# Performance work log

Measured on AMD Instinct MI355X. Metric: run time of the kernel, lower is better.

The kernel has to match this reference:

```python
import math
import jax, jax.numpy as jnp
from jax import lax

D_MODEL = 2048
BATCH = 4
SEQ = 2048
DEPTH = 4
DEC_BATCH = 128
DEC_SEQ = 1

N_AB = (DEPTH + 1) // 2
N_C = DEPTH // 2
D_A = D_MODEL // 2
GS_A = 16
G_A = D_A // GS_A
N_A = 64
D_B = D_MODEL // 2
K_B = 128
H_B = D_B // K_B
V_B = D_B // H_B
D_IN_AB = D_A + 4 * D_B
CHUNK_B = 64
D_RNN = (D_MODEL * 4 // 3) // 256 * 256
NB_C = 16
BS_C = D_RNN // NB_C
CONV_W = 4
LRU_C = 8.0
D_FF = (D_MODEL * 8 // 3) // 128 * 128
N_MOD = 9
EPS = 1e-6


def rmsnorm(x, w):
    xf = x.astype(jnp.float32)
    y = xf * lax.rsqrt(jnp.mean(xf * xf, axis=-1, keepdims=True) + EPS)
    return (y * w.astype(jnp.float32)).astype(x.dtype)


def modulate(h, shift, scale):
    return h * (1.0 + scale) + shift


def swiglu(h, w_gu, w_d):
    gate, up = jnp.split(h @ w_gu, 2, axis=-1)
    return (jax.nn.silu(gate) * up) @ w_d


def cmul(ar, ai, br, bi):
    return ar * br - ai * bi, ar * bi + ai * br


def complex_linear_scan(ar, ai, br, bi):
    def combine(e1, e2):
        a1r, a1i, b1r, b1i = e1
        a2r, a2i, b2r, b2i = e2
        nar, nai = cmul(a2r, a2i, a1r, a1i)
        tr, ti = cmul(a2r, a2i, b1r, b1i)
        return nar, nai, tr + b2r, ti + b2i
    return lax.associative_scan(combine, (ar, ai, br, bi), axis=1)


def real_linear_scan(a, b):
    def combine(e1, e2):
        a1, b1 = e1
        a2, b2 = e2
        return a1 * a2, a2 * b1 + b2
    return lax.associative_scan(combine, (a, b), axis=1)[1]


def s5_mixer(u, h0_re, h0_im, lam_re, lam_im, b_re, b_im, c_re, c_im, d_skip, log_step, w_glu, b_glu):
    f32 = jnp.float32
    Bsz, L, _ = u.shape
    uf = u.astype(f32).reshape(Bsz, L, G_A, GS_A)
    step = jnp.exp(log_step.astype(f32))[:, None]
    lr, li = lam_re.astype(f32), lam_im.astype(f32)
    mag = jnp.exp(lr * step)
    abar_r, abar_i = mag * jnp.cos(li * step), mag * jnp.sin(li * step)
    den = lr * lr + li * li
    pr, pim = abar_r - 1.0, abar_i
    zr = (pr * lr + pim * li) / den
    zi = (pim * lr - pr * li) / den
    bbr, bbi = cmul(zr[..., None], zi[..., None], b_re.astype(f32), b_im.astype(f32))
    xr = jnp.einsum("blgk,gnk->blgn", uf, bbr)
    xi = jnp.einsum("blgk,gnk->blgn", uf, bbi)
    ir, ii = cmul(abar_r, abar_i, h0_re.astype(f32), h0_im.astype(f32))
    xr = xr.at[:, 0].add(ir)
    xi = xi.at[:, 0].add(ii)
    ar = jnp.broadcast_to(abar_r, xr.shape)
    ai = jnp.broadcast_to(abar_i, xr.shape)
    _, _, hr, hi = complex_linear_scan(ar, ai, xr, xi)
    y = (jnp.einsum("blgn,gkn->blgk", hr, c_re.astype(f32))
         - jnp.einsum("blgn,gkn->blgk", hi, c_im.astype(f32)))
    y = y.reshape(Bsz, L, D_A) + d_skip.astype(f32) * u.astype(f32)
    y = jax.nn.gelu(y).astype(u.dtype)
    out = y * jax.nn.sigmoid(y @ w_glu + b_glu)
    return out, hr[:, -1].astype(h0_re.dtype), hi[:, -1].astype(h0_im.dtype)


def hgrn2_mixer(q, fz, iv, g, s0, lb, gnorm_w):
    f32 = jnp.float32
    Bsz, L, _ = q.shape
    lbf = lb.astype(f32)
    log_f = jnp.logaddexp(jnp.log(lbf), jnp.log1p(-lbf) + jax.nn.log_sigmoid(fz.astype(f32)))
    k = -jnp.expm1(log_f)
    C = min(CHUNK_B, L)
    n_chunks = -(-L // C)
    pad = n_chunks * C - L

    def to_chunks(t):
        t = jnp.pad(t.astype(f32), ((0, 0), (0, pad), (0, 0)))
        return t.reshape(Bsz, n_chunks, C, H_B, -1).transpose(1, 0, 3, 2, 4)

    qc, kc, vc, gc = to_chunks(q), to_chunks(k), to_chunks(iv), to_chunks(log_f)
    causal = jnp.tril(jnp.ones((C, C), dtype=bool))[:, :, None]

    def chunk_step(S, inp):
        qb, kb, vb, lfb = inp
        G = jnp.cumsum(lfb, axis=2)
        diff = G[:, :, :, None, :] - G[:, :, None, :, :]
        decay = jnp.exp(jnp.where(causal, diff, -jnp.inf))
        scores = jnp.einsum("bhtk,bhsk,bhtsk->bhts", qb, kb, decay)
        o = (jnp.einsum("bhts,bhsv->bhtv", scores, vb)
             + jnp.einsum("bhtk,bhkv->bhtv", qb * jnp.exp(G), S))
        G_last = G[:, :, -1:, :]
        S_new = (jnp.exp(G_last[:, :, 0, :, None]) * S
                 + jnp.einsum("bhsk,bhsv->bhkv", kb * jnp.exp(G_last - G), vb))
        return S_new, o

    S_fin, o = lax.scan(chunk_step, s0.astype(f32), (qc, kc, vc, gc))
    o = o.transpose(1, 0, 3, 2, 4).reshape(Bsz, n_chunks * C, H_B, V_B)[:, :L]
    o = o * lax.rsqrt(jnp.mean(o * o, axis=-1, keepdims=True) + EPS) * gnorm_w.astype(f32)
    o = o * jax.nn.silu(g.astype(f32).reshape(Bsz, L, H_B, V_B))
    return o.reshape(Bsz, L, D_B).astype(q.dtype), S_fin.astype(s0.dtype)


def block_diag(x, w, b):
    xb = x.reshape(x.shape[0], x.shape[1], NB_C, BS_C)
    return jnp.einsum("blnj,njk->blnk", xb, w).reshape(x.shape) + b


def rglru_block(h, conv_buf, h0, w_in_c, conv_w, conv_b, w_ga, b_ga, w_gx, b_gx, lru_lambda, w_out_c):
    f32 = jnp.float32
    gate_br, xr = jnp.split(h @ w_in_c, 2, axis=-1)
    L = xr.shape[1]
    xp = jnp.concatenate([conv_buf.astype(xr.dtype), xr], axis=1)
    xc = conv_b + xp[:, 0:L] * conv_w[0]
    for j in range(1, CONV_W):
        xc = xc + xp[:, j:j + L] * conv_w[j]
    new_buf = xp[:, L:]
    r = jax.nn.sigmoid(block_diag(xc, w_ga, b_ga).astype(f32))
    ig = jax.nn.sigmoid(block_diag(xc, w_gx, b_gx).astype(f32))
    log_a = LRU_C * r * jax.nn.log_sigmoid(lru_lambda.astype(f32))
    a = jnp.exp(log_a)
    bterm = jnp.sqrt(-jnp.expm1(2.0 * log_a)) * ig * xc.astype(f32)
    bterm = bterm.at[:, 0].add(a[:, 0] * h0.astype(f32))
    hs = real_linear_scan(a, bterm)
    y = (jax.nn.gelu(gate_br.astype(f32)) * hs).astype(h.dtype) @ w_out_c
    return y, new_buf.astype(conv_buf.dtype), hs[:, -1].astype(h0.dtype)


def run_group(x, c, s5_re0, s5_im0, hgrn0, lru0, conv0, P):
    Bsz = x.shape[0]
    lb_all = jnp.cumsum(jax.nn.softmax(P["hg_lb_logits"].astype(jnp.float32), axis=0), axis=0)
    lb_all = lb_all - lb_all[0:1]
    sc = jax.nn.silu(c)
    s5r_l, s5i_l, hg_l, lru_l, conv_l = [], [], [], [], []
    for l in range(DEPTH):
        j = l // 2
        m = (sc @ P["w_ada"][l] + P["b_ada"][l]).reshape(Bsz, N_MOD, 1, D_MODEL)
        h = modulate(rmsnorm(x, P["norm_w"][l, 0]), m[:, 0], m[:, 1])
        x = x + 0.5 * m[:, 2] * swiglu(h, P["w_ffn_gu"][l, 0], P["w_ffn_d"][l, 0])
        h = modulate(rmsnorm(x, P["norm_w"][l, 1]), m[:, 3], m[:, 4])
        if l % 2 == 0:
            z = h @ P["w_in_ab"][j]
            u, q, fz, iv, g = jnp.split(z, [D_A, D_A + D_B, D_A + 2 * D_B, D_A + 3 * D_B], axis=-1)
            ya, s5r, s5i = s5_mixer(u, s5_re0[j], s5_im0[j], P["s5_lam_re"][j], P["s5_lam_im"][j],
                                    P["s5_b_re"][j], P["s5_b_im"][j], P["s5_c_re"][j], P["s5_c_im"][j],
                                    P["s5_d"][j], P["s5_log_step"][j], P["s5_w_glu"][j], P["s5_b_glu"][j])
            yb, hgS = hgrn2_mixer(q, fz, iv, g, hgrn0[j], lb_all[j], P["hg_norm_w"][j])
            mix = jnp.concatenate([ya, yb], axis=-1) @ P["w_out_ab"][j]
            s5r_l.append(s5r)
            s5i_l.append(s5i)
            hg_l.append(hgS)
        else:
            mix, cb, hl = rglru_block(h, conv0[j], lru0[j], P["w_in_c"][j], P["conv_w"][j], P["conv_b"][j],
                                      P["w_gate_a"][j], P["b_gate_a"][j], P["w_gate_x"][j], P["b_gate_x"][j],
                                      P["lru_lambda"][j], P["w_out_c"][j])
            conv_l.append(cb)
            lru_l.append(hl)
        x = x + m[:, 5] * mix
        h = modulate(rmsnorm(x, P["norm_w"][l, 2]), m[:, 6], m[:, 7])
        x = x + 0.5 * m[:, 8] * swiglu(h, P["w_ffn_gu"][l, 1], P["w_ffn_d"][l, 1])
    y = rmsnorm(x, P["final_norm_w"])
    return y, jnp.stack(s5r_l), jnp.stack(s5i_l), jnp.stack(hg_l), jnp.stack(lru_l), jnp.stack(conv_l)


def setup_inputs(seed: int = 0) -> dict:
    key = jax.random.key(seed)
    ks = iter(jax.random.split(key, 64))
    f32 = jnp.float32

    def nrm(shape, scale):
        return jax.random.normal(next(ks), shape, f32) * scale

    n_idx = jnp.arange(N_A, dtype=f32)
    a0 = jax.random.uniform(next(ks), (N_C, D_RNN), f32, 0.9, 0.999)
    p = a0 ** (1.0 / LRU_C)
    return {
        "x_prompt": nrm((BATCH, SEQ, D_MODEL), 1.0),
        "x_sample": nrm((DEC_BATCH, DEC_SEQ, D_MODEL), 1.0),
        "state_s5_re": nrm((N_AB, DEC_BATCH, G_A, N_A), 0.1),
        "state_s5_im": nrm((N_AB, DEC_BATCH, G_A, N_A), 0.1),
        "state_hgrn": nrm((N_AB, DEC_BATCH, H_B, K_B, V_B), 0.5),
        "state_lru": nrm((N_C, DEC_BATCH, D_RNN), 0.5),
        "state_conv": nrm((N_C, DEC_BATCH, CONV_W - 1, D_RNN), 1.0),
        "c_prompt": nrm((BATCH, D_MODEL), 1.0),
        "c_sample": nrm((DEC_BATCH, D_MODEL), 1.0),
        "norm_w": 1.0 + nrm((DEPTH, 3, D_MODEL), 0.02),
        "final_norm_w": 1.0 + nrm((D_MODEL,), 0.02),
        "w_ada": nrm((DEPTH, D_MODEL, N_MOD * D_MODEL), 0.5 * D_MODEL ** -0.5),
        "b_ada": nrm((DEPTH, N_MOD * D_MODEL), 0.02),
        "w_ffn_gu": nrm((DEPTH, 2, D_MODEL, 2 * D_FF), D_MODEL ** -0.5),
        "w_ffn_d": nrm((DEPTH, 2, D_FF, D_MODEL), D_FF ** -0.5),
        "w_in_ab": nrm((N_AB, D_MODEL, D_IN_AB), D_MODEL ** -0.5),
        "s5_lam_re": -0.5 * (1.0 + nrm((N_AB, G_A, N_A), 0.01)),
        "s5_lam_im": math.pi * n_idx + nrm((N_AB, G_A, N_A), 0.01),
        "s5_b_re": nrm((N_AB, G_A, N_A, GS_A), (2 * GS_A) ** -0.5),
        "s5_b_im": nrm((N_AB, G_A, N_A, GS_A), (2 * GS_A) ** -0.5),
        "s5_c_re": nrm((N_AB, G_A, GS_A, N_A), N_A ** -0.5),
        "s5_c_im": nrm((N_AB, G_A, GS_A, N_A), N_A ** -0.5),
        "s5_d": nrm((N_AB, D_A), 0.5),
        "s5_log_step": jax.random.uniform(next(ks), (N_AB, G_A), f32, math.log(1e-3), math.log(1e-1)),
        "s5_w_glu": nrm((N_AB, D_A, D_A), D_A ** -0.5),
        "s5_b_glu": nrm((N_AB, D_A), 0.02),
        "hg_lb_logits": nrm((N_AB, D_B), 0.1),
        "hg_norm_w": 1.0 + nrm((N_AB, V_B), 0.02),
        "w_out_ab": nrm((N_AB, D_A + D_B, D_MODEL), (D_A + D_B) ** -0.5),
# ... rest of the reference not shown
```

## Files before the change

### kernel.hip

```cpp
#include <hip/hip_runtime.h>
#include <cstdio>
#include <cstdint>

namespace pg8 {
#define PG8_LAS __attribute__((address_space(3)))
typedef unsigned short bf16_t;
typedef short bf16x8 __attribute__((ext_vector_type(8)));
typedef float f32x4 __attribute__((ext_vector_type(4)));
typedef unsigned u32x4 __attribute__((ext_vector_type(4)));
constexpr int BM = 256, BK = 64, HALF = 128, HTB = HALF * BK * 2  , STAGE_BYTES = 8 * HTB, NXCD = 8, WGM = 8;

__host__ __device__ __forceinline__ int lds_byte(int r, int c) { const int st = (r >> 4) * 2 + (c >> 5), rr = r & 15, cc = c & 31, ob = rr * 64 + cc * 2; return st * 1024 + (ob ^ (((ob >> 9) & 1) << 5)); }
__host__ __device__ __forceinline__ void stage_rc(int b, int& R, int& C) { const int st = b / 1024, sb = b % 1024, swz = sb ^ (((sb >> 9) & 1) << 5); R = (st >> 1) * 16 + swz / 64; C = (st & 1) * 32 + (swz % 64) / 2; }
__host__ __device__ __forceinline__ int perm32(int rho) { const int n = rho >> 4, i = rho & 15; return 8 * (i >> 2) + 4 * n + (i & 3); }

struct Unit { int pm, pn, ks; };
struct Gemm { const bf16_t* A; const bf16_t* Bt; int lda, ldb, K; };

struct StaticOrder {
    int nM, nN, nwg, G, c;
    __host__ __device__ void init(int nM_, int nN_, int G_, int c_) { nM = nM_; nN = nN_; nwg = nM * nN; G = G_; c = c_; }
    __host__ __device__ bool next(int i, Unit& u) const {
        const long L = (long)i * G + c; if (L >= nwg) return false;
        int wgid = (int)L; { const int q = nwg / NXCD, r = nwg % NXCD, xcd = wgid % NXCD, off = wgid / NXCD; wgid = (xcd < r ? xcd * (q + 1) : r * (q + 1) + (xcd - r) * q) + off; }
// ... 118 lines not shown
        if (!has_next) break;
#pragma unroll
        for (int a = 0; a < 2; ++a)
#pragma unroll
            for (int b = 0; b < 2; ++b)
#pragma unroll
                for (int m = 0; m < 4; ++m)
#pragma unroll
                    for (int n = 0; n < 2; ++n) acc[a][b][m][n] = (f32x4){0.f, 0.f, 0.f, 0.f};
        cur = nxt; cA = nA; cB = nB; ++ui;
        if constexpr (ALIGN_EPI) { if (wr == 1) PG8_BAR; }
    }
    PG8_WAIT_V(0);
    if constexpr (!ALIGN_EPI) { if (wr == 0) PG8_BAR; }
    PG8_BAR;
    if constexpr (Epi::AFTER_DRAIN) { E.fused(acc, cur, wr, wc, fr, fq, lds, wid, lane); S.done(cur); }
#undef PG8_SA
#undef PG8_SB
#undef PG8_STAGE
#undef PG8_LDA
#undef PG8_LDB
#undef PG8_MMA
#undef PG8_WAIT_V
#undef PG8_WAIT_L
#undef PG8_BAR
#undef PG8_SCHED
}
}

using pg8::f32x4; using pg8::u32x4; using pg8::Unit; using pg8::cvt_pk_bf16;
typedef unsigned short bf16;
typedef float f32x2 __attribute__((ext_vector_type(2)));
typedef unsigned u32x2 __attribute__((ext_vector_type(2)));
#define LAS __attribute__((address_space(3)))
constexpr int NWAVES = 8, NTHR = 512;
constexpr int D = 2048, TP = 8192, TS = 128, TT = 8320, MP = 8448, NPAN = 33;
constexpr int DFF = 5376, DIN = 5120, DRNN = 2560, DA = 1024;
constexpr int NMODW = 18432, MODLD = 73728;
constexpr float EPS = 1e-6f;
constexpr int LDS_BYTES = 147456;
constexpr int MISC_OFF = 131072 + 320;

constexpr size_t al256(size_t x) { return (x + 255) & ~(size_t)255; }
constexpr size_t WS_CTL = 0, CTL_BYTES = 1u << 20;
constexpr size_t WS_WGU = WS_CTL + CTL_BYTES;
constexpr size_t WS_WD = WS_WGU + (size_t)8 * 10752 * 2048 * 2;
constexpr size_t WS_WINAB = WS_WD + (size_t)8 * 2048 * 5376 * 2;
constexpr size_t WS_WGLU = WS_WINAB + (size_t)2 * 5120 * 2048 * 2;
constexpr size_t WS_WOUTAB = WS_WGLU + (size_t)2 * 1024 * 1024 * 2;
constexpr size_t WS_WINC = WS_WOUTAB + (size_t)2 * 2048 * 2048 * 2;
constexpr size_t WS_WOUTC = WS_WINC + (size_t)2 * 5120 * 2048 * 2;
constexpr size_t WS_WGATE = WS_WOUTC + (size_t)2 * 2048 * 2560 * 2;
constexpr size_t WS_WADA = WS_WGATE + (size_t)2 * 5120 * 2560 * 2;
constexpr size_t WS_SC = WS_WADA + (size_t)73728 * 2048 * 2;
constexpr size_t WS_MOD = WS_SC + (size_t)256 * 2048 * 2;
constexpr size_t WS_X = WS_MOD + (size_t)256 * 73728 * 4;
constexpr size_t WS_H = WS_X + (size_t)MP * D * 4;
constexpr size_t WS_HID = WS_H + (size_t)MP * D * 2;
constexpr size_t WS_Z = WS_HID + (size_t)MP * DFF * 2;
constexpr size_t WS_XR = WS_Z + (size_t)MP * DIN * 2;
constexpr size_t WS_XC = WS_XR + (size_t)MP * DRNN * 4;
constexpr size_t WS_XCB = WS_XC + (size_t)MP * DRNN * 4;
constexpr size_t WS_AA = WS_XCB + (size_t)MP * DRNN * 2;
constexpr size_t WS_BB = WS_AA + (size_t)MP * DRNN * 4;
constexpr size_t WS_MIX = WS_BB + (size_t)MP * DRNN * 4;
constexpr size_t WS_YA = WS_MIX + (size_t)MP * DRNN * 2;
// ... 134 lines not shown
    static constexpr bool PERM = true, AFTER_DRAIN = false;
    bf16* O; int ldc;
    __device__ __forceinline__ void operator()(const f32x4 (&acc)[2][2][4][2], const Unit& u, int wr, int wc, int fr, int fq) const {
        const int row0 = u.pm * 256 + wr * 64 + fr, col0 = u.pn * 256 + wc * 32 + 8 * fq;
#pragma unroll
        for (int ai = 0; ai < 2; ++ai)
#pragma unroll
            for (int m = 0; m < 4; ++m) { bf16* rowp = O + (size_t)(row0 + ai * 128 + m * 16) * ldc + col0;
#pragma unroll
                for (int bj = 0; bj < 2; ++bj) { const f32x4 v0 = acc[ai][bj][m][0], v1 = acc[ai][bj][m][1];
                    u32x4 w; w.x = cvt_pk_bf16(v0[0], v0[1]); w.y = cvt_pk_bf16(v0[2], v0[3]); w.z = cvt_pk_bf16(v1[0], v1[1]); w.w = cvt_pk_bf16(v1[2], v1[3]);
                    *(u32x4*)(rowp + bj * 128) = w; } }
    }
};
struct EpiGU {
    static constexpr bool PERM = true, AFTER_DRAIN = false;
    bf16* O;
    __device__ __forceinline__ void operator()(const f32x4 (&acc)[2][2][4][2], const Unit& u, int wr, int wc, int fr, int fq) const {
        const int row0 = u.pm * 256 + wr * 64 + fr, col0 = u.pn * 128 + wc * 32 + 8 * fq;
#pragma unroll
        for (int ai = 0; ai < 2; ++ai)
#pragma unroll
            for (int m = 0; m < 4; ++m) { bf16* rowp = O + (size_t)(row0 + ai * 128 + m * 16) * DFF + col0;
                float h[8];
#pragma unroll
                for (int n = 0; n < 2; ++n)
#pragma unroll
                    for (int i = 0; i < 4; ++i) h[4 * n + i] = fsilu(acc[ai][0][m][n][i]) * acc[ai][1][m][n][i];
                u32x4 w; w.x = cvt_pk_bf16(h[0], h[1]); w.y = cvt_pk_bf16(h[2], h[3]); w.z = cvt_pk_bf16(h[4], h[5]); w.w = cvt_pk_bf16(h[6], h[7]);
                *(u32x4*)rowp = w; }
    }
};
struct EpiRes {
    static constexpr bool PERM = false, AFTER_DRAIN = false;
    float* X; const float* mod; float scale;
    __device__ __forceinline__ void operator()(const f32x4 (&acc)[2][2][4][2], const Unit& u, int wr, int wc, int fr, int fq) const {
        const int row0 = u.pm * 256 + wr * 64 + fr, col0 = u.pn * 256 + wc * 32 + 4 * fq;
        float* xb = X + (size_t)row0 * D + col0; const float* mp = mod + (size_t)(row0 >> 11) * MODLD + col0;
        f32x4 g[2][2];
#pragma unroll
        for (int bj = 0; bj < 2; ++bj)
#pragma unroll
            for (int n = 0; n < 2; ++n) g[bj][n] = *(const f32x4*)(mp + bj * 128 + n * 16) * scale;
#pragma unroll
        for (int ai = 0; ai < 2; ++ai) { f32x4 xv[4][2][2];
#pragma unroll
            for (int m = 0; m < 4; ++m)
#pragma unroll
                for (int bj = 0; bj < 2; ++bj)
#pragma unroll
                    for (int n = 0; n < 2; ++n) xv[m][bj][n] = *(const f32x4*)(xb + (size_t)(ai * 128 + m * 16) * D + bj * 128 + n * 16);
#pragma unroll
            for (int m = 0; m < 4; ++m)
#pragma unroll
                for (int bj = 0; bj < 2; ++bj)
#pragma unroll
                    for (int n = 0; n < 2; ++n) *(f32x4*)(xb + (size_t)(ai * 128 + m * 16) * D + bj * 128 + n * 16) = xv[m][bj][n] + g[bj][n] * acc[ai][bj][m][n];
            asm volatile("" ::: "memory"); }
    }
};
struct EpiResPart {
    static constexpr bool PERM = false, AFTER_DRAIN = false;
    float* P; const float* mod; float scale;
    __device__ __forceinline__ void operator()(const f32x4 (&acc)[2][2][4][2], const Unit& u, int wr, int wc, int fr, int fq) const {
        const int row0 = u.pm * 256 + wr * 64 + fr, col0 = u.pn * 256 + wc * 32 + 4 * fq;
#pragma unroll
        for (int m = 0; m < 4; ++m) { const int row = row0 + m * 16;
            if (row < TT) { float* pp = P + ((size_t)u.ks * 128 + (row - TP)) * D + col0; const float* mp = mod + (size_t)mrow_of(row) * MODLD + col0;
#pragma unroll
                for (int bj = 0; bj < 2; ++bj)
#pragma unroll
                    for (int n = 0; n < 2; ++n) { const f32x4 g = *(const f32x4*)(mp + bj * 128 + n * 16); *(f32x4*)(pp + bj * 128 + n * 16) = (g * scale) * acc[0][bj][m][n]; } }
            asm volatile("" ::: "memory"); }
    }
};
struct EpiInC {
    static constexpr bool PERM = true, AFTER_DRAIN = false;
    bf16* GB; bf16* XR;
    __device__ __forceinline__ void operator()(const f32x4 (&acc)[2][2][4][2], const Unit& u, int wr, int wc, int fr, int fq) const {
        const int row0 = u.pm * 256 + wr * 64 + fr; const bool gate = u.pn < 10; bf16* base = gate ? GB : XR; const int col0 = (gate ? u.pn : u.pn - 10) * 256 + wc * 32 + 8 * fq;
#pragma unroll
        for (int ai = 0; ai < 2; ++ai)
#pragma unroll
            for (int m = 0; m < 4; ++m) { bf16* rowp = base + (size_t)(row0 + ai * 128 + m * 16) * DRNN + col0;
#pragma unroll
                for (int bj = 0; bj < 2; ++bj) { f32x4 v0 = acc[ai][bj][m][0], v1 = acc[ai][bj][m][1];
                    if (gate) {
#pragma unroll
                        for (int i = 0; i < 4; ++i) { v0[i] = fgelu(v0[i]); v1[i] = fgelu(v1[i]); } }
                    u32x4 w; w.x = cvt_pk_bf16(v0[0], v0[1]); w.y = cvt_pk_bf16(v0[2], v0[3]); w.z = cvt_pk_bf16(v1[0], v1[1]); w.w = cvt_pk_bf16(v1[2], v1[3]);
// ... 131 lines not shown
    const int r = F.lane & 15, kq = F.lane >> 4;
    for (int item = item0; item < 1152; item += istride) { const int l = item / 288, n0 = (item % 288) * 64;
        const float* W = INP(I_WADA) + (size_t)l * 2048 * NMODW + (size_t)(kq * 8) * NMODW + n0 + 4 * r; const bf16* sp = SC + (size_t)r * D + kq * 8;
        f32x4 acc[9][4];
#pragma unroll
        for (int bt = 0; bt < 9; ++bt)
#pragma unroll
            for (int e = 0; e < 4; ++e) acc[bt][e] = (f32x4){0.f, 0.f, 0.f, 0.f};
#pragma unroll 2
        for (int ks = 0; ks < 64; ++ks) { f32x4 w[8];
#pragma unroll
            for (int i = 0; i < 8; ++i) w[i] = __builtin_nontemporal_load((const f32x4*)(W + (size_t)(ks * 32 + i) * NMODW));
            pg8::bf16x8 wb[4];
#pragma unroll
            for (int e = 0; e < 4; ++e) { u32x4 o; o.x = cvt_pk_bf16(w[0][e], w[1][e]); o.y = cvt_pk_bf16(w[2][e], w[3][e]); o.z = cvt_pk_bf16(w[4][e], w[5][e]); o.w = cvt_pk_bf16(w[6][e], w[7][e]); wb[e] = __builtin_bit_cast(pg8::bf16x8, o); }
#pragma unroll
            for (int bt = 0; bt < 9; ++bt) { const pg8::bf16x8 sa = *(const pg8::bf16x8*)(sp + (size_t)(bt * 16) * D + ks * 32);
#pragma unroll
                for (int e = 0; e < 4; ++e) acc[bt][e] = __builtin_amdgcn_mfma_f32_16x16x32_bf16(wb[e], sa, acc[bt][e], 0, 0, 0); }
        }
        const float* bias = INP(I_BADA) + (size_t)l * NMODW + n0 + 16 * kq; f32x4 bv[4];
#pragma unroll
        for (int t = 0; t < 4; ++t) bv[t] = *(const f32x4*)(bias + 4 * t);
#pragma unroll
        for (int bt = 0; bt < 9; ++bt) { const int brow = bt * 16 + r;
            if (brow < 132) { float* op = MOD + (size_t)brow * MODLD + (size_t)l * NMODW + n0 + 16 * kq;
#pragma unroll
                for (int t = 0; t < 4; ++t) *(f32x4*)(op + 4 * t) = (f32x4){acc[bt][0][t], acc[bt][1][t], acc[bt][2][t], acc[bt][3][t]} + bv[t]; } }
    }
}

__device__ __forceinline__ void phase_prologue(const Frame& F) {
    unsigned char* ws = WSP;
    { f32x4* X4 = (f32x4*)(ws + WS_X); const f32x4* xp = (const f32x4*)INP(I_XP); const f32x4* xs = (const f32x4*)INP(I_XS);
      for (int i = F.gt; i < MP * 512; i += F.NT) { const int row = i >> 9; f32x4 v = (f32x4){0.f, 0.f, 0.f, 0.f};
          if (row < TP) v = xp[i]; else if (row < TT) v = xs[i - TP * 512]; X4[i] = v; } }
    { u32x4* Hp = (u32x4*)(ws + WS_H + (size_t)TT * D * 2); for (int i = F.gt; i < (MP - TT) * D / 8; i += F.NT) Hp[i] = (u32x4){0u, 0u, 0u, 0u}; }
    { u32x2* S2 = (u32x2*)(ws + WS_SC);
      for (int i = F.gt; i < 256 * 512; i += F.NT) { const int row = i >> 9, c4 = i & 511; f32x4 v = (f32x4){0.f, 0.f, 0.f, 0.f};
          if (row < 4) v = ((const f32x4*)INP(I_CP))[row * 512 + c4]; else if (row < 132) v = ((const f32x4*)INP(I_CS))[(row - 4) * 512 + c4];
          u32x2 w; w.x = cvt_pk_bf16(fsilu(v[0]), fsilu(v[1])); w.y = cvt_pk_bf16(fsilu(v[2]), fsilu(v[3])); S2[i] = w; } }
    { float* LB = (float*)(ws + WS_LB); const float* lg = INP(I_LBL);
      for (int i = F.gt; i < 1024; i += F.NT) { const float l0 = lg[i], l1 = lg[1024 + i], mx = fmaxf(l0, l1), e0 = expf(l0 - mx), e1 = expf(l1 - mx), s0 = e0 / (e0 + e1), s1 = e1 / (e0 + e1);
          LB[i] = s0 - s0; LB[1024 + i] = (s0 + s1) - s0; } }
    { float* LL = (float*)(ws + WS_LL); const float* lam = INP(I_LAMBDA);
      for (int i = F.gt; i < 2 * DRNN; i += F.NT) LL[i] = -8.0f * log1pf(expf(-lam[i])); }
    { bf16* WG = (bf16*)(ws + WS_WGATE);
      for (int i = F.gt; i < 2 * 20 * 256 * 48; i += F.NT) { const int k8 = i % 48, r = (i / 48) & 255, pn = (i / (48 * 256)) % 20, j = i / (48 * 256 * 20);
          const int ch = 128 * pn + (r & 127), bl = ch / 160, jc = ch % 160; int ks = ((pn * 128) / 160) * 160; ks = ks < 2176 ? ks : 2176;
          const float* W = (r < 128 ? INP(I_WGA) : INP(I_WGX)) + (size_t)(j * 16 + bl) * 160 * 160 + jc; float v[8];
#pragma unroll
          for (int e = 0; e < 8; ++e) { const int ci = ks + k8 * 8 + e; const int cin = ci - bl * 160; v[e] = (cin >= 0 && cin < 160) ? W[(size_t)cin * 160] : 0.f; }
          u32x4 w; w.x = cvt_pk_bf16(v[0], v[1]); w.y = cvt_pk_bf16(v[2], v[3]); w.z = cvt_pk_bf16(v[4], v[5]); w.w = cvt_pk_bf16(v[6], v[7]);
          *(u32x4*)(WG + ((size_t)(j * 20 + pn) * 256 + r) * 2560 + ks + k8 * 8) = w; } }
}


__device__ __forceinline__ void phase_ada_conv(const Frame& F) {
    const int pair = F.bx >> 1, odd = F.bx & 1, nA = odd ? 4 : 5;
    if (F.G == 256) {
        if (F.wave < nA) phase_ada(F, pair * 9 + (odd ? 5 + F.wave : F.wave), 1152);
        else { const int cw = pair * 7 + (odd ? 3 + (F.wave - 4) : (F.wave - 5)); for (int it = cw; it < CONV_PRO; it += 896) conv_ordered(it, F.lane); }
    } else { phase_ada(F, F.gw, F.NGW); for (int it = F.gw; it < CONV_PRO; it += F.NGW) conv_ordered(it, F.lane); }
}

__device__ __forceinline__ float row_ss(const f32x4 (&v)[8]) { float s = 0.f;
#pragma unroll
    for (int jx = 0; jx < 8; ++jx) s += (v[jx][0] * v[jx][0] + v[jx][1] * v[jx][1]) + (v[jx][2] * v[jx][2] + v[jx][3] * v[jx][3]);
    return 1.0f / sqrtf(wave_sum(s) * (1.0f / D) + EPS); }
__device__ __forceinline__ void sample_row_fold(float* X, const float* PART, int row, int nsplit, int lane, f32x4 (&v)[8]) {
    f32x4* xr = (f32x4*)(X + (size_t)row * D) + lane;
#pragma unroll
    for (int jx = 0; jx < 8; ++jx) v[jx] = xr[64 * jx];
    if (nsplit > 0) {
        for (int ks = 0; ks < nsplit; ++ks) { const f32x4* pp = (const f32x4*)(PART + ((size_t)ks * 128 + (row - TP)) * D) + lane;
#pragma unroll
            for (int jx = 0; jx < 8; ++jx) v[jx] += pp[64 * jx]; }
#pragma unroll
        for (int jx = 0; jx < 8; ++jx) xr[64 * jx] = v[jx]; }
}
__device__ __forceinline__ void phase_norm(const Frame& F, int l, int which, int nsplit) {
    float* X = (float*)(WSP + WS_X); const float* PART = (const float*)(WSP + WS_PART); bf16* H = (bf16*)(WSP + WS_H); const float* MOD = (const float*)(WSP + WS_MOD);
    const float* nw = INP(I_NW) + (size_t)(l * 3 + which) * D; const float* mbase = MOD + (size_t)l * NMODW + (size_t)(3 * which) * D;
    LAS float* T = (LAS float*)F.lds;
    for (int i = F.tid; i < 4 * 512; i += NTHR) { const int b = i >> 9, c4 = (i & 511) * 4; const f32x4 w = *(const f32x4*)(nw + c4), sh = *(const f32x4*)(mbase + (size_t)b * MODLD + c4), sc = *(const f32x4*)(mbase + (size_t)b * MODLD + D + c4);
        *(LAS f32x4*)(T + (b * 2) * 2048 + c4) = w * (sc + 1.0f); *(LAS f32x4*)(T + (b * 2 + 1) * 2048 + c4) = sh; }
    if (F.gw < TS) { const int row = TP + F.gw; f32x4 v[8]; sample_row_fold(X, PART, row, nsplit, F.lane, v); const float rs = row_ss(v);
        const float* mp = mbase + (size_t)(4 + F.gw) * MODLD; u32x2* hp = (u32x2*)(H + (size_t)row * D) + F.lane;
#pragma unroll
        for (int jx = 0; jx < 8; ++jx) { const int c = 4 * (F.lane + 64 * jx); const f32x4 w = *(const f32x4*)(nw + c), sh = *(const f32x4*)(mp + c), sc = *(const f32x4*)(mp + D + c);
            const f32x4 h = (v[jx] * rs) * w * (sc + 1.0f) + sh; u32x2 o; o.x = cvt_pk_bf16(h[0], h[1]); o.y = cvt_pk_bf16(h[2], h[3]); hp[64 * jx] = o; } }
    __syncthreads();
    for (int row = F.gw; row < TP; row += 2 * F.NGW) { const int rowb = row + F.NGW; const bool hasb = rowb < TP;
        const f32x4* xa = (const f32x4*)(X + (size_t)row * D) + F.lane; const f32x4* xb = (const f32x4*)(X + (size_t)(hasb ? rowb : row) * D) + F.lane; f32x4 va[8], vb[8];
#pragma unroll
        for (int jx = 0; jx < 8; ++jx) { va[jx] = xa[64 * jx]; vb[jx] = xb[64 * jx]; }
        const float ra = row_ss(va), rb = row_ss(vb);
        const LAS float* ta = T + ((row >> 11) * 2) * 2048; const LAS float* tb = T + (((hasb ? rowb : row) >> 11) * 2) * 2048;
        u32x2* ha = (u32x2*)(H + (size_t)row * D) + F.lane; u32x2* hb = (u32x2*)(H + (size_t)rowb * D) + F.lane;
#pragma unroll
        for (int jx = 0; jx < 8; ++jx) { const int c = 4 * (F.lane + 64 * jx);
            const f32x4 h = (va[jx] * ra) * *(const LAS f32x4*)(ta + c) + *(const LAS f32x4*)(ta + 2048 + c); u32x2 o; o.x = cvt_pk_bf16(h[0], h[1]); o.y = cvt_pk_bf16(h[2], h[3]); ha[64 * jx] = o;
            if (hasb) { const f32x4 g = (vb[jx] * rb) * *(const LAS f32x4*)(tb + c) + *(const LAS f32x4*)(tb + 2048 + c); u32x2 q; q.x = cvt_pk_bf16(g[0], g[1]); q.y = cvt_pk_bf16(g[2], g[3]); hb[64 * jx] = q; } }
    }
    __syncthreads();
}
__device__ __forceinline__ void phase_final(const Frame& F, int nsplit) {
    float* X = (float*)(WSP + WS_X); const float* PART = (const float*)(WSP + WS_PART); const float* fw = INP(I_FNW); float* out = OUTP + O_Y;
    if (F.gw < TS) { const int row = TP + F.gw; f32x4 v[8]; sample_row_fold(X, PART, row, nsplit, F.lane, v); const float rs = row_ss(v); f32x4* op = (f32x4*)(out + (size_t)row * D) + F.lane;
#pragma unroll
        for (int jx = 0; jx < 8; ++jx) { const f32x4 w = *(const f32x4*)(fw + 4 * (F.lane + 64 * jx)); op[64 * jx] = (v[jx] * rs) * w; } }
    for (int row = F.gw; row < TP; row += F.NGW) {
        const f32x4* xr = (const f32x4*)(X + (size_t)row * D) + F.lane; f32x4 v[8];
#pragma unroll
        for (int jx = 0; jx < 8; ++jx) v[jx] = xr[64 * jx];
        const float rs = row_ss(v); f32x4* op = (f32x4*)(out + (size_t)row * D) + F.lane;
#pragma unroll
        for (int jx = 0; jx < 8; ++jx) { const f32x4 w = *(const f32x4*)(fw + 4 * (F.lane + 64 * jx)); op[64 * jx] = (v[jx] * rs) * w; }
    }
}

__device__ __forceinline__ void s5_params(int j, int g, int n, float& ar, float& ai, float (&bbr)[16], float (&bbi)[16]) {
    const float step = expf(INP(I_LSTEP)[j * 64 + g]); const int gi = (j * 64 + g) * 64 + n;
    const float lr = INP(I_LAMRE)[gi], li = INP(I_LAMIM)[gi], mag = expf(lr * step); float sn, cs; sincos_acc(li * step, sn, cs);
    ar = mag * cs; ai = mag * sn;
    const float den = lr * lr + li * li, pr = ar - 1.0f, pim = ai, zr = (pr * lr + pim * li) / den, zi = (pim * lr - pr * li) / den;
    const f32x4* br = (const f32x4*)(INP(I_BRE) + (size_t)gi * 16); const f32x4* bi = (const f32x4*)(INP(I_BIM) + (size_t)gi * 16);
#pragma unroll
    for (int q = 0; q < 4; ++q) { const f32x4 r4 = br[q], i4 = bi[q];
#pragma unroll
        for (int e = 0; e < 4; ++e) { bbr[4 * q + e] = zr * r4[e] - zi * i4[e]; bbi[4 * q + e] = zr * i4[e] + zi * r4[e]; } }
}
__device__ __forceinline__ void s5_load_u(const bf16* Z, int row0, int g, LAS float* ut, int lane) {
    const u32x4* p = (const u32x4*)(Z + (size_t)(row0 + lane) * DIN + g * 16); const u32x4 w0 = p[0], w1 = p[1];
    LAS f32x4* o = (LAS f32x4*)(ut + lane * 16);
    o[0] = (f32x4){bflo(w0.x), bfhi(w0.x), bflo(w0.y), bfhi(w0.y)}; o[1] = (f32x4){bflo(w0.z), bfhi(w0.z), bflo(w0.w), bfhi(w0.w)};
    o[2] = (f32x4){bflo(w1.x), bfhi(w1.x), bflo(w1.y), bfhi(w1.y)}; o[3] = (f32x4){bflo(w1.z), bfhi(w1.z), bflo(w1.w), bfhi(w1.w)};
    asm volatile("s_waitcnt lgkmcnt(0)" ::: "memory");
}
#define S5_STEP(utrow) do { const LAS f32x4* _u = (const LAS f32x4*)(utrow); const f32x4 u0 = _u[0], u1 = _u[1], u2 = _u[2], u3 = _u[3]; float xr = 0.f, xi = 0.f; \
    _Pragma("unroll") for (int e = 0; e < 4; ++e) { xr = fmaf(bbr[e], u0[e], xr); xi = fmaf(bbi[e], u0[e], xi); xr = fmaf(bbr[4 + e], u1[e], xr); xi = fmaf(bbi[4 + e], u1[e], xi); \
        xr = fmaf(bbr[8 + e], u2[e], xr); xi = fmaf(bbi[8 + e], u2[e], xi); xr = fmaf(bbr[12 + e], u3[e], xr); xi = fmaf(bbi[12 + e], u3[e], xi); } \
    const float nr = fmaf(ar, hr, fmaf(-ai, hi, xr)), ni = fmaf(ar, hi, fmaf(ai, hr, xi)); hr = nr; hi = ni; } while (0)

__device__ __forceinline__ void s5_sample(const Frame& F, int j) {
    const bf16* Z = (const bf16*)(WSP + WS_Z); bf16* YA = (bf16*)(WSP + WS_YA);
    LAS float* hb = (LAS float*)(F.lds + F.wave * 4096);
    for (int item = F.vcu; item < 256; item += F.G) { const int g = item >> 2, bq = item & 3, n = F.lane;
        float ar, ai, bbr[16], bbi[16]; s5_params(j, g, n, ar, ai, bbr, bbi);
        for (int i = 0; i < 4; ++i) { const int b = bq * 32 + F.wave * 4 + i, row = TP + b;
            const u32x4* p = (const u32x4*)(Z + (size_t)row * DIN + g * 16); const u32x4 w0 = p[0], w1 = p[1];
// ... 214 lines not shown
#pragma unroll
            for (int e = 0; e < 8; ++e) { x0[e] = cbuf[e]; x1[e] = cbuf[DRNN + e]; x2[e] = cbuf[2 * DRNN + e]; ob[e] = x1[e]; ob[DRNN + e] = x2[e]; ob[2 * DRNN + e] = x3[e]; } }
        float xc[8];
#pragma unroll
        for (int e = 0; e < 8; ++e) xc[e] = cb[c8 + e] + x0[e] * cw[c8 + e] + x1[e] * cw[DRNN + c8 + e] + x2[e] * cw[2 * DRNN + c8 + e] + x3[e] * cw[3 * DRNN + c8 + e];
        u32x4 w; w.x = cvt_pk_bf16(xc[0], xc[1]); w.y = cvt_pk_bf16(xc[2], xc[3]); w.z = cvt_pk_bf16(xc[4], xc[5]); w.w = cvt_pk_bf16(xc[6], xc[7]); *(u32x4*)(XCB + (size_t)row * DRNN + c8) = w; }
}
__device__ __forceinline__ void lru_scan1(const Frame& F) {
    const unsigned* AB = (const unsigned*)(WSP + WS_AA); float* P = (float*)(WSP + WS_LRUP);
    for (int i = F.gt; i < 4 * 16 * 1280; i += F.NT) { const int cp = i % 1280, bc = i / 1280; const size_t base = (size_t)(bc * 128) * DRNN + 2 * cp;
        f32x2 L = (f32x2){0.f, 0.f}, Bv = (f32x2){0.f, 0.f};
#pragma unroll 8
        for (int t = 0; t < 128; ++t) { const u32x2 w = *(const u32x2*)(AB + base + (size_t)t * DRNN); const f32x2 la = (f32x2){bflo(w.x), bflo(w.y)}, bv = (f32x2){bfhi(w.x), bfhi(w.y)};
            L += la; Bv = (f32x2){__expf(la[0]), __expf(la[1])} * Bv + bv; }
        *(f32x4*)(P + (size_t)i * 4) = (f32x4){__expf(L[0]), __expf(L[1]), Bv[0], Bv[1]}; }
}
__device__ __forceinline__ void lru_scan2(const Frame& F, int j) {
    const unsigned* AB = (const unsigned*)(WSP + WS_AA); const float* P = (const float*)(WSP + WS_LRUP);
    const bf16* GB = (const bf16*)(WSP + WS_Z); bf16* MIX = (bf16*)(WSP + WS_MIX);
    for (int i = F.gt; i < 4 * 16 * 1280; i += F.NT) { const int cp = i % 1280, bc = i / 1280, c = bc & 15, b = bc >> 4; const size_t base = (size_t)(bc * 128) * DRNN + 2 * cp;
        f32x2 h = (f32x2){0.f, 0.f};
        for (int cc = 0; cc < c; ++cc) { const f32x4 pv = *(const f32x4*)(P + (size_t)((b * 16 + cc) * 1280 + cp) * 4); h = (f32x2){pv[0], pv[1]} * h + (f32x2){pv[2], pv[3]}; }
#pragma unroll 8
        for (int t = 0; t < 128; ++t) { const size_t o = base + (size_t)t * DRNN; const u32x2 w = *(const u32x2*)(AB + o); const unsigned gw = *(const unsigned*)(GB + o);
            h = (f32x2){__expf(bflo(w.x)), __expf(bflo(w.y))} * h + (f32x2){bfhi(w.x), bfhi(w.y)}; *(unsigned*)(MIX + o) = cvt_pk_bf16(bflo(gw) * h[0], bfhi(gw) * h[1]); }
        if (c == 15) *(f32x2*)(OUTP + O_PLRU + (size_t)(j * 4 + b) * DRNN + 2 * cp) = h; }
    for (int i = F.gt; i < TS * 1280; i += F.NT) { const int cp = i % 1280, b = i / 1280; const size_t o = (size_t)(TP + b) * DRNN + 2 * cp;
        const u32x2 w = *(const u32x2*)(AB + o); const f32x2 h0 = *(const f32x2*)(INP(I_LRU) + (size_t)(j * 128 + b) * DRNN + 2 * cp); const unsigned gw = *(const unsigned*)(GB + o);
        const f32x2 h = (f32x2){__expf(bflo(w.x)), __expf(bflo(w.y))} * h0 + (f32x2){bfhi(w.x), bfhi(w.y)}; *(f32x2*)(OUTP + O_SLRU + (size_t)(j * 128 + b) * DRNN + 2 * cp) = h; *(unsigned*)(MIX + o) = cvt_pk_bf16(bflo(gw) * h[0], bfhi(gw) * h[1]); }
}

#define GEMM_CALL(EpiT, OrdT, E, Aptr, Bptr, LDA, LDB, KK, NM, NN) do { pg8::Gemm g_{(const pg8::bf16_t*)(Aptr), (const pg8::bf16_t*)(Bptr), (LDA), (LDB), (KK)}; OrdT S_; S_.init((NM), (NN), F.G, F.bx); \
    pg8::gemm_phase<EpiT, OrdT, true, true>(F.lds, g_, S_, (E), F.tid); } while (0)
#define GEMM_RES(MODP, SCALE, Aptr, Bptr, LDK, NSPL) do { { EpiRes E{(float*)(ws + WS_X), (MODP), (SCALE)}; GEMM_CALL(EpiRes, pg8::StaticOrder, E, Aptr, Bptr, LDK, LDK, LDK, 32, 8); } \
    { EpiResPart E2{(float*)(ws + WS_PART), (MODP), (SCALE)}; pg8::Gemm g_{(const pg8::bf16_t*)(Aptr), (const pg8::bf16_t*)(Bptr), (LDK), (LDK), (LDK) / (NSPL)}; pg8::SplitKOrder S_; S_.init(32, 8, (NSPL), (LDK) / (NSPL), F.G, F.bx); \
      pg8::gemm_phase<EpiResPart, pg8::SplitKOrder, true, true>(F.lds, g_, S_, E2, F.tid); } } while (0)
__device__ __forceinline__ Frame make_frame(LAS unsigned char* lds, int wid) {
    Frame F; F.lds = lds; int ln = (int)__builtin_amdgcn_mbcnt_hi(~0u, __builtin_amdgcn_mbcnt_lo(~0u, 0u)); asm volatile("" : "+v"(ln)); int bx = blockIdx.x; asm volatile("" : "+s"(bx));
    F.lane = ln; F.wave = wid; F.tid = wid * 64 + ln; F.G = gridDim.x; F.bx = bx;
    F.vcu = (F.G % 8 == 0) ? (bx % 8) * (F.G / 8) + bx / 8 : bx;
    F.gw = F.vcu * NWAVES + F.wave; F.NGW = F.G * NWAVES; F.gt = F.vcu * NTHR + F.tid; F.NT = F.G * NTHR; return F;
}
__global__ void __launch_bounds__(NTHR, 2) fwd_kernel(Args a_unused) {
    extern __shared__ __attribute__((aligned(16))) unsigned char lds_raw[];
    LAS unsigned char* const lds = (LAS unsigned char*)lds_raw;
    volatile LAS unsigned* MISC = (volatile LAS unsigned*)(lds + MISC_OFF);
    for (int u = threadIdx.x; u < (LDS_BYTES - 131072) / 4; u += NTHR) ((LAS unsigned*)(lds + 131072))[u] = 0u;
    __syncthreads();
    int wid0 = __builtin_amdgcn_readfirstlane((int)threadIdx.x >> 6); asm volatile("" : "+s"(wid0)); const int wid = wid0;
    XcdBarrier bar = xcd_barrier_post((unsigned*)(WSP + WS_CTL) + CW_BAR, MISC + 8, wid);
    const int lo = (int)(unsigned)kargs()[N_IN + 2], hi = (int)(unsigned)(kargs()[N_IN + 2] >> 32); int ph = 0;
#define PH_BEGIN if (ph >= lo && ph < hi) { const Frame F = make_frame(lds, wid); unsigned char* const ws = WSP;
#define PH_END } if (ph >= lo && ph + 1 < hi) xcd_barrier(bar); ++ph;

    PH_BEGIN phase_prologue(F); PH_END
    PH_BEGIN phase_ada_conv(F); PH_END

    for (int l = 0; l < 4; ++l) {
        const int j = l >> 1;
#define MODL ((const float*)(ws + WS_MOD) + (size_t)l * NMODW)
        for (int s = 0; s < 2; ++s) {
            if (s == 1) {
                PH_BEGIN phase_norm(F, l, 1, 7); PH_END
                if ((l & 1) == 0) {
                    PH_BEGIN { EpiBf16 E{(bf16*)(ws + WS_Z), DIN}; GEMM_CALL(EpiBf16, pg8::StaticOrder, E, ws + WS_H, ws + WS_WINAB + (size_t)j * 5120 * 2048 * 2, 2048, 2048, 2048, NPAN, 20); conv_slot(F, l, 1, 148); } PH_END
                    PH_BEGIN s5_sample(F, j); __syncthreads(); hgrn_h1(F, j); hgrn_sample(F, j); PH_END
                    PH_BEGIN hgrn_h2(F, j); s5_fused(F, j); PH_END
// ... 46 lines not shown
```

Measured before the change: 6.822 ms.

## Store residual stream in fp16 instead of fp32 to halve traffic

New measurement: 6.580 ms. 3.5% less time.

```diff
diff --git a/kernel.hip b/kernel.hip
--- a/kernel.hip
+++ b/kernel.hip
@@ -174,6 +174,9 @@
 typedef unsigned short bf16;
 typedef float f32x2 __attribute__((ext_vector_type(2)));
 typedef unsigned u32x2 __attribute__((ext_vector_type(2)));
+typedef _Float16 h16;
+typedef _Float16 h16x8 __attribute__((ext_vector_type(8)));
+typedef float f32x8 __attribute__((ext_vector_type(8)));
 #define LAS __attribute__((address_space(3)))
 constexpr int NWAVES = 8, NTHR = 512;
 constexpr int D = 2048, TP = 8192, TS = 128, TT = 8320, MP = 8448, NPAN = 33;
@@ -374,30 +377,27 @@
     }
 };
 struct EpiRes {
-    static constexpr bool PERM = false, AFTER_DRAIN = false;
-    float* X; const float* mod; float scale;
+    static constexpr bool PERM = true, AFTER_DRAIN = false;
+    h16* X; const float* mod; float scale;
     __device__ __forceinline__ void operator()(const f32x4 (&acc)[2][2][4][2], const Unit& u, int wr, int wc, int fr, int fq) const {
-        const int row0 = u.pm * 256 + wr * 64 + fr, col0 = u.pn * 256 + wc * 32 + 4 * fq;
-        float* xb = X + (size_t)row0 * D + col0; const float* mp = mod + (size_t)(row0 >> 11) * MODLD + col0;
+        const int row0 = u.pm * 256 + wr * 64 + fr, col0 = u.pn * 256 + wc * 32 + 8 * fq;
+        h16* xb = X + (size_t)row0 * D + col0; const float* mp = mod + (size_t)(row0 >> 11) * MODLD + col0;
         f32x4 g[2][2];
 #pragma unroll
         for (int bj = 0; bj < 2; ++bj)
 #pragma unroll
-            for (int n = 0; n < 2; ++n) g[bj][n] = *(const f32x4*)(mp + bj * 128 + n * 16) * scale;
-#pragma unroll
-        for (int ai = 0; ai < 2; ++ai) { f32x4 xv[4][2][2];
+            for (int n = 0; n < 2; ++n) g[bj][n] = *(const f32x4*)(mp + bj * 128 + 4 * n) * scale;
+#pragma unroll
+        for (int ai = 0; ai < 2; ++ai) { h16x8 xv[4][2];
 #pragma unroll
             for (int m = 0; m < 4; ++m)
 #pragma unroll
-                for (int bj = 0; bj < 2; ++bj)
-#pragma unroll
-                    for (int n = 0; n < 2; ++n) xv[m][bj][n] = *(const f32x4*)(xb + (size_t)(ai * 128 + m * 16) * D + bj * 128 + n * 16);
+                for (int bj = 0; bj < 2; ++bj) xv[m][bj] = *(const h16x8*)(xb + (size_t)(ai * 128 + m * 16) * D + bj * 128);
 #pragma unroll
             for (int m = 0; m < 4; ++m)
 #pragma unroll
-                for (int bj = 0; bj < 2; ++bj)
-#pragma unroll
-                    for (int n = 0; n < 2; ++n) *(f32x4*)(xb + (size_t)(ai * 128 + m * 16) * D + bj * 128 + n * 16) = xv[m][bj][n] + g[bj][n] * acc[ai][bj][m][n];
+                for (int bj = 0; bj < 2; ++bj) { const f32x8 xf = __builtin_convertvector(xv[m][bj], f32x8); const f32x4 v0 = g[bj][0] * acc[ai][bj][m][0], v1 = g[bj][1] * acc[ai][bj][m][1];
+                    const f32x8 o = xf + (f32x8){v0[0], v0[1], v0[2], v0[3], v1[0], v1[1], v1[2], v1[3]}; *(h16x8*)(xb + (size_t)(ai * 128 + m * 16) * D + bj * 128) = __builtin_convertvector(o, h16x8); }
             asm volatile("" ::: "memory"); }
     }
 };
@@ -595,9 +595,9 @@
 
 __device__ __forceinline__ void phase_prologue(const Frame& F) {
     unsigned char* ws = WSP;
-    { f32x4* X4 = (f32x4*)(ws + WS_X); const f32x4* xp = (const f32x4*)INP(I_XP); const f32x4* xs = (const f32x4*)INP(I_XS);
-      for (int i = F.gt; i < MP * 512; i += F.NT) { const int row = i >> 9; f32x4 v = (f32x4){0.f, 0.f, 0.f, 0.f};
-          if (row < TP) v = xp[i]; else if (row < TT) v = xs[i - TP * 512]; X4[i] = v; } }
+    { h16x8* X8 = (h16x8*)(ws + WS_X); const f32x8* xp = (const f32x8*)INP(I_XP); const f32x8* xs = (const f32x8*)INP(I_XS);
+      for (int i = F.gt; i < MP * 256; i += F.NT) { const int row = i >> 8; f32x8 v = (f32x8){0.f, 0.f, 0.f, 0.f, 0.f, 0.f, 0.f, 0.f};
+          if (row < TP) v = xp[i]; else if (row < TT) v = xs[i - TP * 256]; X8[i] = __builtin_convertvector(v, h16x8); } }
     { u32x4* Hp = (u32x4*)(ws + WS_H + (size_t)TT * D * 2); for (int i = F.gt; i < (MP - TT) * D / 8; i += F.NT) Hp[i] = (u32x4){0u, 0u, 0u, 0u}; }
     { u32x2* S2 = (u32x2*)(ws + WS_SC);
       for (int i = F.gt; i < 256 * 512; i += F.NT) { const int row = i >> 9, c4 = i & 511; f32x4 v = (f32x4){0.f, 0.f, 0.f, 0.f};
@@ -627,59 +627,61 @@
     } else { phase_ada(F, F.gw, F.NGW); for (int it = F.gw; it < CONV_PRO; it += F.NGW) conv_ordered(it, F.lane); }
 }
 
-__device__ __forceinline__ float row_ss(const f32x4 (&v)[8]) { float s = 0.f;
-#pragma unroll
-    for (int jx = 0; jx < 8; ++jx) s += (v[jx][0] * v[jx][0] + v[jx][1] * v[jx][1]) + (v[jx][2] * v[jx][2] + v[jx][3] * v[jx][3]);
+__device__ __forceinline__ float row_ss(const f32x8 (&v)[4]) { float s = 0.f;
+#pragma unroll
+    for (int jx = 0; jx < 4; ++jx) s += ((v[jx][0] * v[jx][0] + v[jx][1] * v[jx][1]) + (v[jx][2] * v[jx][2] + v[jx][3] * v[jx][3])) + ((v[jx][4] * v[jx][4] + v[jx][5] * v[jx][5]) + (v[jx][6] * v[jx][6] + v[jx][7] * v[jx][7]));
     return 1.0f / sqrtf(wave_sum(s) * (1.0f / D) + EPS); }
-__device__ __forceinline__ void sample_row_fold(float* X, const float* PART, int row, int nsplit, int lane, f32x4 (&v)[8]) {
-    f32x4* xr = (f32x4*)(X + (size_t)row * D) + lane;
-#pragma unroll
-    for (int jx = 0; jx < 8; ++jx) v[jx] = xr[64 * jx];
+__device__ __forceinline__ f32x8 cat8(const f32x4 a, const f32x4 b) { return (f32x8){a[0], a[1], a[2], a[3], b[0], b[1], b[2], b[3]}; }
+__device__ __forceinline__ u32x4 pack8(const f32x8 h) { u32x4 o; o.x = cvt_pk_bf16(h[0], h[1]); o.y = cvt_pk_bf16(h[2], h[3]); o.z = cvt_pk_bf16(h[4], h[5]); o.w = cvt_pk_bf16(h[6], h[7]); return o; }
+__device__ __forceinline__ void sample_row_fold(h16* X, const float* PART, int row, int nsplit, int lane, f32x8 (&v)[4]) {
+    h16x8* xr = (h16x8*)(X + (size_t)row * D) + lane;
+#pragma unroll
+    for (int jx = 0; jx < 4; ++jx) v[jx] = __builtin_convertvector(xr[64 * jx], f32x8);
     if (nsplit > 0) {
-        for (int ks = 0; ks < nsplit; ++ks) { const f32x4* pp = (const f32x4*)(PART + ((size_t)ks * 128 + (row - TP)) * D) + lane;
-#pragma unroll
-            for (int jx = 0; jx < 8; ++jx) v[jx] += pp[64 * jx]; }
-#pragma unroll
-        for (int jx = 0; jx < 8; ++jx) xr[64 * jx] = v[jx]; }
+        for (int ks = 0; ks < nsplit; ++ks) { const f32x8* pp = (const f32x8*)(PART + ((size_t)ks * 128 + (row - TP)) * D) + lane;
+#pragma unroll
+            for (int jx = 0; jx < 4; ++jx) v[jx] += pp[64 * jx]; }
+#pragma unroll
+        for (int jx = 0; jx < 4; ++jx) xr[64 * jx] = __builtin_convertvector(v[jx], h16x8); }
 }
 __device__ __forceinline__ void phase_norm(const Frame& F, int l, int which, int nsplit) {
-    float* X = (float*)(WSP + WS_X); const float* PART = (const float*)(WSP + WS_PART); bf16* H = (bf16*)(WSP + WS_H); const float* MOD = (const float*)(WSP + WS_MOD);
+    h16* X = (h16*)(WSP + WS_X); const float* PART = (const float*)(WSP + WS_PART); bf16* H = (bf16*)(WSP + WS_H); const float* MOD = (const float*)(WSP + WS_MOD);
     const float* nw = INP(I_NW) + (size_t)(l * 3 + which) * D; const float* mbase = MOD + (size_t)l * NMODW + (size_t)(3 * which) * D;
     LAS float* T = (LAS float*)F.lds;
     for (int i = F.tid; i < 4 * 512; i += NTHR) { const int b = i >> 9, c4 = (i & 511) * 4; const f32x4 w = *(const f32x4*)(nw + c4), sh = *(const f32x4*)(mbase + (size_t)b * MODLD + c4), sc = *(const f32x4*)(mbase + (size_t)b * MODLD + D + c4);
         *(LAS f32x4*)(T + (b * 2) * 2048 + c4) = w * (sc + 1.0f); *(LAS f32x4*)(T + (b * 2 + 1) * 2048 + c4) = sh; }
-    if (F.gw < TS) { const int row = TP + F.gw; f32x4 v[8]; sample_row_fold(X, PART, row, nsplit, F.lane, v); const float rs = row_ss(v);
-        const float* mp = mbase + (size_t)(4 + F.gw) * MODLD; u32x2* hp = (u32x2*)(H + (size_t)row * D) + F.lane;
-#pragma unroll
-        for (int jx = 0; jx < 8; ++jx) { const int c = 4 * (F.lane + 64 * jx); const f32x4 w = *(const f32x4*)(nw + c), sh = *(const f32x4*)(mp + c), sc = *(const f32x4*)(mp + D + c);
-            const f32x4 h = (v[jx] * rs) * w * (sc + 1.0f) + sh; u32x2 o; o.x = cvt_pk_bf16(h[0], h[1]); o.y = cvt_pk_bf16(h[2], h[3]); hp[64 * jx] = o; } }
+    if (F.gw < TS) { const int row = TP + F.gw; f32x8 v[4]; sample_row_fold(X, PART, row, nsplit, F.lane, v); const float rs = row_ss(v);
+        const float* mp = mbase + (size_t)(4 + F.gw) * MODLD; u32x4* hp = (u32x4*)(H + (size_t)row * D) + F.lane;
+#pragma unroll
+        for (int jx = 0; jx < 4; ++jx) { const int c = 8 * (F.lane + 64 * jx); const f32x8 w = cat8(*(const f32x4*)(nw + c), *(const f32x4*)(nw + c + 4)), sh = cat8(*(const f32x4*)(mp + c), *(const f32x4*)(mp + c + 4)), sc = cat8(*(const f32x4*)(mp + D + c), *(const f32x4*)(mp + D + c + 4));
+            hp[64 * jx] = pack8((v[jx] * rs) * w * (sc + 1.0f) + sh); } }
     __syncthreads();
     for (int row = F.gw; row < TP; row += 2 * F.NGW) { const int rowb = row + F.NGW; const bool hasb = rowb < TP;
-        const f32x4* xa = (const f32x4*)(X + (size_t)row * D) + F.lane; const f32x4* xb = (const f32x4*)(X + (size_t)(hasb ? rowb : row) * D) + F.lane; f32x4 va[8], vb[8];
-#pragma unroll
-        for (int jx = 0; jx < 8; ++jx) { va[jx] = xa[64 * jx]; vb[jx] = xb[64 * jx]; }
+        const h16x8* xa = (const h16x8*)(X + (size_t)row * D) + F.lane; const h16x8* xb = (const h16x8*)(X + (size_t)(hasb ? rowb : row) * D) + F.lane; f32x8 va[4], vb[4];
+#pragma unroll
+        for (int jx = 0; jx < 4; ++jx) { va[jx] = __builtin_convertvector(xa[64 * jx], f32x8); vb[jx] = __builtin_convertvector(xb[64 * jx], f32x8); }
         const float ra = row_ss(va), rb = row_ss(vb);
         const LAS float* ta = T + ((row >> 11) * 2) * 2048; const LAS float* tb = T + (((hasb ? rowb : row) >> 11) * 2) * 2048;
-        u32x2* ha = (u32x2*)(H + (size_t)row * D) + F.lane; u32x2* hb = (u32x2*)(H + (size_t)rowb * D) + F.lane;
-#pragma unroll
-        for (int jx = 0; jx < 8; ++jx) { const int c = 4 * (F.lane + 64 * jx);
-            const f32x4 h = (va[jx] * ra) * *(const LAS f32x4*)(ta + c) + *(const LAS f32x4*)(ta + 2048 + c); u32x2 o; o.x = cvt_pk_bf16(h[0], h[1]); o.y = cvt_pk_bf16(h[2], h[3]); ha[64 * jx] = o;
-            if (hasb) { const f32x4 g = (vb[jx] * rb) * *(const LAS f32x4*)(tb + c) + *(const LAS f32x4*)(tb + 2048 + c); u32x2 q; q.x = cvt_pk_bf16(g[0], g[1]); q.y = cvt_pk_bf16(g[2], g[3]); hb[64 * jx] = q; } }
+        u32x4* ha = (u32x4*)(H + (size_t)row * D) + F.lane; u32x4* hb = (u32x4*)(H + (size_t)rowb * D) + F.lane;
+#pragma unroll
+        for (int jx = 0; jx < 4; ++jx) { const int c = 8 * (F.lane + 64 * jx);
+            ha[64 * jx] = pack8((va[jx] * ra) * cat8(*(const LAS f32x4*)(ta + c), *(const LAS f32x4*)(ta + c + 4)) + cat8(*(const LAS f32x4*)(ta + 2048 + c), *(const LAS f32x4*)(ta + 2048 + c + 4)));
+            if (hasb) hb[64 * jx] = pack8((vb[jx] * rb) * cat8(*(const LAS f32x4*)(tb + c), *(const LAS f32x4*)(tb + c + 4)) + cat8(*(const LAS f32x4*)(tb + 2048 + c), *(const LAS f32x4*)(tb + 2048 + c + 4))); }
     }
     __syncthreads();
 }
 __device__ __forceinline__ void phase_final(const Frame& F, int nsplit) {
-    float* X = (float*)(WSP + WS_X); const float* PART = (const float*)(WSP + WS_PART); const float* fw = INP(I_FNW); float* out = OUTP + O_Y;
-    if (F.gw < TS) { const int row = TP + F.gw; f32x4 v[8]; sample_row_fold(X, PART, row, nsplit, F.lane, v); const float rs = row_ss(v); f32x4* op = (f32x4*)(out + (size_t)row * D) + F.lane;
-#pragma unroll
-        for (int jx = 0; jx < 8; ++jx) { const f32x4 w = *(const f32x4*)(fw + 4 * (F.lane + 64 * jx)); op[64 * jx] = (v[jx] * rs) * w; } }
+    h16* X = (h16*)(WSP + WS_X); const float* PART = (const float*)(WSP + WS_PART); const float* fw = INP(I_FNW); float* out = OUTP + O_Y;
+    if (F.gw < TS) { const int row = TP + F.gw; f32x8 v[4]; sample_row_fold(X, PART, row, nsplit, F.lane, v); const float rs = row_ss(v); f32x8* op = (f32x8*)(out + (size_t)row * D) + F.lane;
+#pragma unroll
+        for (int jx = 0; jx < 4; ++jx) { const int c = 8 * (F.lane + 64 * jx); op[64 * jx] = (v[jx] * rs) * cat8(*(const f32x4*)(fw + c), *(const f32x4*)(fw + c + 4)); } }
     for (int row = F.gw; row < TP; row += F.NGW) {
-        const f32x4* xr = (const f32x4*)(X + (size_t)row * D) + F.lane; f32x4 v[8];
-#pragma unroll
-        for (int jx = 0; jx < 8; ++jx) v[jx] = xr[64 * jx];
-        const float rs = row_ss(v); f32x4* op = (f32x4*)(out + (size_t)row * D) + F.lane;
-#pragma unroll
-        for (int jx = 0; jx < 8; ++jx) { const f32x4 w = *(const f32x4*)(fw + 4 * (F.lane + 64 * jx)); op[64 * jx] = (v[jx] * rs) * w; }
+        const h16x8* xr = (const h16x8*)(X + (size_t)row * D) + F.lane; f32x8 v[4];
+#pragma unroll
+        for (int jx = 0; jx < 4; ++jx) v[jx] = __builtin_convertvector(xr[64 * jx], f32x8);
+        const float rs = row_ss(v); f32x8* op = (f32x8*)(out + (size_t)row * D) + F.lane;
+#pragma unroll
+        for (int jx = 0; jx < 4; ++jx) { const int c = 8 * (F.lane + 64 * jx); op[64 * jx] = (v[jx] * rs) * cat8(*(const f32x4*)(fw + c), *(const f32x4*)(fw + c + 4)); }
     }
 }
 
@@ -960,7 +962,7 @@
 
 #define GEMM_CALL(EpiT, OrdT, E, Aptr, Bptr, LDA, LDB, KK, NM, NN) do { pg8::Gemm g_{(const pg8::bf16_t*)(Aptr), (const pg8::bf16_t*)(Bptr), (LDA), (LDB), (KK)}; OrdT S_; S_.init((NM), (NN), F.G, F.bx); \
     pg8::gemm_phase<EpiT, OrdT, true, true>(F.lds, g_, S_, (E), F.tid); } while (0)
-#define GEMM_RES(MODP, SCALE, Aptr, Bptr, LDK, NSPL) do { { EpiRes E{(float*)(ws + WS_X), (MODP), (SCALE)}; GEMM_CALL(EpiRes, pg8::StaticOrder, E, Aptr, Bptr, LDK, LDK, LDK, 32, 8); } \
+#define GEMM_RES(MODP, SCALE, Aptr, Bptr, LDK, NSPL) do { { EpiRes E{(h16*)(ws + WS_X), (MODP), (SCALE)}; GEMM_CALL(EpiRes, pg8::StaticOrder, E, Aptr, Bptr, LDK, LDK, LDK, 32, 8); } \
     { EpiResPart E2{(float*)(ws + WS_PART), (MODP), (SCALE)}; pg8::Gemm g_{(const pg8::bf16_t*)(Aptr), (const pg8::bf16_t*)(Bptr), (LDK), (LDK), (LDK) / (NSPL)}; pg8::SplitKOrder S_; S_.init(32, 8, (NSPL), (LDK) / (NSPL), F.G, F.bx); \
       pg8::gemm_phase<EpiResPart, pg8::SplitKOrder, true, true>(F.lds, g_, S_, E2, F.tid); } } while (0)
 __device__ __forceinline__ Frame make_frame(LAS unsigned char* lds, int wid) {
```
